# Performance work log

Hardware: AMD Instinct MI355X
Metric: run time of the kernel (lower is better)

The kernel has to match this reference:

```python
import math
import jax
import jax.numpy as jnp
from jax import lax
import numpy as np

D_MODEL = 2048
BATCH = 4
SEQ = 4096
DEPTH = 2

GRID_W = 64
CTX_LEN = 256

DN_ALPHA = (2 * DEPTH) ** 0.25
DN_BETA = (8 * DEPTH) ** -0.25
N_SUB = 3
N_MOD = 3 * N_SUB
FFN_HALF = 0.5
D_FF = 5632
LN_EPS = 1e-5
RMS_EPS = 1e-6

BRANCH_W = D_MODEL // 2
N_BRANCH = 3

ATT_DH = 64
ATT_DV = 2 * ATT_DH
ATT_HEADS = BRANCH_W // ATT_DV
ATT_QK_W = ATT_HEADS * 2 * ATT_DH
ATT_BLOCK = 128
ROPE_BASE = 10000.0
ROPE_FREQS = ATT_DH // 4
LAMBDA_INIT_BASE = 0.8
LAMBDA_INIT_SPAN = 0.6
LAMBDA_INIT_RATE = 0.3

SSD_P = 64
SSD_HEADS = BRANCH_W // SSD_P
SSD_GROUPS = 4
SSD_HPG = SSD_HEADS // SSD_GROUPS
SSD_N = 128
SSD_CONV = 5
SSD_CHUNK = 128
SSD_INNER = SSD_HEADS * SSD_P
SSD_BC_W = SSD_GROUPS * SSD_N
SSD_XBC_W = SSD_INNER + 2 * SSD_BC_W
SSD_NORM_GROUP = SSD_INNER // SSD_GROUPS

S5_CH = BRANCH_W
S5_GROUP_CH = 16
S5_GROUPS = S5_CH // S5_GROUP_CH
S5_N = 64

IN_SPLITS = (ATT_QK_W, ATT_QK_W, ATT_HEADS * ATT_DV, SSD_INNER, SSD_XBC_W,
             2 * SSD_HEADS, S5_CH, N_BRANCH * D_MODEL)
IN_COLS = sum(IN_SPLITS)


def split_cols(t, sizes):
    cuts = [int(v) for v in np.cumsum(sizes)[:-1]]
    return jnp.split(t, cuts, axis=-1)


def flip_time(t, direction):
    return jnp.flip(t, axis=1) if direction else t


def layer_norm(t, g, b):
    tf = t.astype(jnp.float32)
    mu = jnp.mean(tf, axis=-1, keepdims=True)
    var = jnp.mean(jnp.square(tf - mu), axis=-1, keepdims=True)
    return ((tf - mu) * lax.rsqrt(var + LN_EPS) * g + b).astype(t.dtype)


def rms_norm(t, w):
    tf = t.astype(jnp.float32)
    return (tf * lax.rsqrt(jnp.mean(jnp.square(tf), axis=-1, keepdims=True) + RMS_EPS) * w).astype(t.dtype)


def swiglu(h, w1, w3, w2):
    return (jax.nn.silu(h @ w1) * (h @ w3)) @ w2


def adaln(m, j):
    return m[..., 3 * j, :], m[..., 3 * j + 1, :], m[..., 3 * j + 2, :]


def modulate(t, shift, scale):
    return t * (1.0 + scale) + shift


def post_norm(t, update, g, b):
    return layer_norm(DN_ALPHA * t + update, g, b)


def half_ffn(t, m, j, w1, w3, w2, g, b):
    shift, scale, gate = adaln(m, j)
    return post_norm(t, FFN_HALF * gate * swiglu(modulate(t, shift, scale), w1, w3, w2), g, b)


def axial_rope_tables(seq_len):
    rows = seq_len // GRID_W
    row = jnp.repeat(jnp.arange(rows), GRID_W)
    col = jnp.tile(jnp.arange(GRID_W), rows)
    inv = ROPE_BASE ** (-jnp.arange(ROPE_FREQS, dtype=jnp.float32) / ROPE_FREQS)
    ang = jnp.stack([row[:, None] * inv, col[:, None] * inv], axis=1)
    return jnp.cos(ang), jnp.sin(ang)


def apply_axial_rope(t, cos, sin):
    tr = t.astype(jnp.float32).reshape(*t.shape[:-1], 2, 2, ROPE_FREQS)
    t1, t2 = tr[..., 0, :], tr[..., 1, :]
    cs, sn = cos[:, None, None], sin[:, None, None]
    out = jnp.stack([t1 * cs - t2 * sn, t2 * cs + t1 * sn], axis=-2)
    return out.reshape(t.shape).astype(t.dtype)


def diff_attention(q, k, v, qc, kc, vc, lam_vec, subln_w, lam_init):
    bsz, seq = q.shape[:2]
    cos, sin = axial_rope_tables(seq)
    q = apply_axial_rope(q, cos, sin)
    k = apply_axial_rope(k, cos, sin)
    lv = lam_vec.astype(jnp.float32)
    lam = jnp.exp(jnp.sum(lv[0] * lv[1])) - jnp.exp(jnp.sum(lv[2] * lv[3])) + lam_init
    k_all = jnp.concatenate([kc, k], axis=1)
    v_all = jnp.concatenate([vc, v], axis=1)

    def attend(qb, kk, vv):
        s = jnp.einsum('bqhjd,bkhjd->bhjqk', qb, kk, preferred_element_type=jnp.float32) * (ATT_DH ** -0.5)
        p = jax.nn.softmax(s, axis=-1)
        a = p[:, :, 0] - lam * p[:, :, 1]
        return jnp.einsum('bhqk,bkhe->bqhe', a.astype(vv.dtype), vv)

    n_blk = seq // ATT_BLOCK
    q_blocks = q.reshape(bsz, n_blk, ATT_BLOCK, ATT_HEADS, 2, ATT_DH).swapaxes(0, 1)
    o = lax.map(lambda qb: attend(qb, k_all, v_all), q_blocks)
    o = o.swapaxes(0, 1).reshape(bsz, seq, ATT_HEADS, ATT_DV)
    oc = attend(qc, kc, vc)

    def heads_out(t):
        return (rms_norm(t, subln_w) * (1.0 - lam_init)).reshape(*t.shape[:2], ATT_HEADS * ATT_DV)

    return heads_out(o), heads_out(oc)


def dwconv_centred(u, w, b):
    out = lax.conv_general_dilated(
        u, w[:, None, :].astype(u.dtype), window_strides=(1,),
        padding=((SSD_CONV // 2, SSD_CONV // 2),),
        dimension_numbers=('NWC', 'WIO', 'NWC'), feature_group_count=u.shape[-1])
    return out + b.astype(u.dtype)


def ssd_chunked(xs, dt, a, bm, cm, h0):
    bsz, T, G, E, P = xs.shape
    N = bm.shape[-1]
    L = SSD_CHUNK
    nc = T // L
    f32 = jnp.float32
    xdt = (xs.astype(f32) * dt[..., None]).reshape(bsz, nc, L, G, E, P)
    bc = bm.astype(f32).reshape(bsz, nc, L, G, N)
    cc = cm.astype(f32).reshape(bsz, nc, L, G, N)
    da = (dt * a).reshape(bsz, nc, L, G, E).transpose(0, 1, 3, 4, 2)
    da_cs = jnp.cumsum(da, axis=-1)
    seg = da_cs[..., :, None] - da_cs[..., None, :]
    lower = jnp.tril(jnp.ones((L, L), dtype=bool))
    decay = jnp.where(lower, jnp.exp(jnp.where(lower, seg, 0.0)), 0.0)
    cb = jnp.einsum('bclgn,bcsgn->bcgls', cc, bc)
    y_diag = jnp.einsum('bcgels,bcsgep->bclgep', cb[:, :, :, None] * decay, xdt)
    to_end = jnp.exp(da_cs[..., -1:] - da_cs).transpose(0, 1, 4, 2, 3)
    states = jnp.einsum('bclgn,bclgep->bcgepn', bc, xdt * to_end[..., None])
    chunk_decay = jnp.exp(da_cs[..., -1])

    def carry_step(h, inp):
        dec, st = inp
        return h * dec[..., None, None] + st, h

    h_last, h_prev = lax.scan(carry_step, h0.astype(f32),
                              (chunk_decay.swapaxes(0, 1), states.swapaxes(0, 1)))
    h_prev = h_prev.swapaxes(0, 1)
    from_start = jnp.exp(da_cs).transpose(0, 1, 4, 2, 3)[..., None]
    y_off = jnp.einsum('bclgn,bcgepn->bclgep', cc, h_prev) * from_start
    return (y_diag + y_off).reshape(bsz, T, G, E, P), h_last


def mamba2_mixer(z, xbc, dt, zc, xbcc, dtc, conv_w, conv_b, a_log, dt_bias, d_skip, norm_w):
    f32 = jnp.float32
    a = -jnp.exp(a_log.astype(f32)).reshape(2, SSD_GROUPS, SSD_HPG)
    dsk = d_skip.astype(f32).reshape(SSD_GROUPS, SSD_HPG, 1)

    def prep(xbc_t, dt_t):
        bsz, T = xbc_t.shape[:2]
        xbc_t = jax.nn.silu(dwconv_centred(xbc_t, conv_w, conv_b))
        xs, bm, cm = split_cols(xbc_t, (SSD_INNER, SSD_BC_W, SSD_BC_W))
        xs = xs.reshape(bsz, T, SSD_GROUPS, SSD_HPG, SSD_P)
        bm = bm.reshape(bsz, T, SSD_GROUPS, SSD_N)
        cm = cm.reshape(bsz, T, SSD_GROUPS, SSD_N)
        dts = jax.nn.softplus(dt_t.astype(f32).reshape(bsz, T, 2, SSD_GROUPS, SSD_HPG)
                              + dt_bias.astype(f32).reshape(2, SSD_GROUPS, SSD_HPG))
        return xs, bm, cm, dts

    xs, bm, cm, dts = prep(xbc, dt)
    xsc, bmc, cmc, dtsc = prep(xbcc, dtc)
    y = xs.astype(f32) * dsk
    yc = xsc.astype(f32) * dsk
    h0 = jnp.zeros((xs.shape[0], SSD_GROUPS, SSD_HPG, SSD_P, SSD_N), f32)
    for direction in range(2):
        fl = lambda t: flip_time(t, direction)
        y_c, h_c = ssd_chunked(fl(xsc), fl(dtsc[:, :, direction]), a[direction], fl(bmc), fl(cmc), h0)
        y_l, _ = ssd_chunked(fl(xs), fl(dts[:, :, direction]), a[direction], fl(bm), fl(cm), h_c)
        yc = yc + fl(y_c)
        y = y + fl(y_l)

    def gate_norm(y_t, z_t):
        bsz, T = z_t.shape[:2]
        gated = y_t.reshape(bsz, T, SSD_INNER) * jax.nn.silu(z_t.astype(f32))
        normed = rms_norm(gated.reshape(bsz, T, SSD_GROUPS, SSD_NORM_GROUP),
                          norm_w.reshape(SSD_GROUPS, SSD_NORM_GROUP))
        return normed.reshape(bsz, T, SSD_INNER).astype(z_t.dtype)

    return gate_norm(y, z), gate_norm(yc, zc)


def complex_affine_combine(e1, e2):
    a1r, a1i, b1r, b1i = e1
    a2r, a2i, b2r, b2i = e2
    return (a1r * a2r - a1i * a2i, a1r * a2i + a1i * a2r,
            a2r * b1r - a2i * b1i + b2r, a2r * b1i + a2i * b1r + b2i)


def s5_scan(u, lam_re, lam_im, log_step, b_re, b_im, c_re, c_im, h0_re, h0_im):
    T = u.shape[1]
    step = jnp.exp(log_step)[:, None]
    mag = jnp.exp(lam_re * step)
    ang = lam_im * step
    ab_re, ab_im = mag * jnp.cos(ang), mag * jnp.sin(ang)
    den = lam_re * lam_re + lam_im * lam_im
    k_re = ((ab_re - 1.0) * lam_re + ab_im * lam_im) / den
    k_im = (ab_im * lam_re - (ab_re - 1.0) * lam_im) / den
    bb_re = k_re[..., None] * b_re - k_im[..., None] * b_im
    bb_im = k_re[..., None] * b_im + k_im[..., None] * b_re
    bu_re = jnp.einsum('btgh,gnh->btgn', u, bb_re)
    bu_im = jnp.einsum('btgh,gnh->btgn', u, bb_im)
    a_re = jnp.broadcast_to(ab_re, (1, T) + ab_re.shape)
    a_im = jnp.broadcast_to(ab_im, (1, T) + ab_im.shape)
    p_re, p_im, h_re, h_im = lax.associative_scan(
        complex_affine_combine, (a_re, a_im, bu_re, bu_im), axis=1)
    h_re, h_im = (h_re + p_re * h0_re[:, None] - p_im * h0_im[:, None],
                  h_im + p_re * h0_im[:, None] + p_im * h0_re[:, None])
    y = jnp.einsum('btgn,ghn->btgh', h_re, c_re) - jnp.einsum('btgn,ghn->btgh', h_im, c_im)
    return y, h_re[:, -1], h_im[:, -1]

# ... rest of the reference not shown
```

## Files before the change

### kernel.hip

```cpp
#include <hip/hip_runtime.h>
#include <hip/hip_bf16.h>
#include <cstdio>
#include <cstdint>
#include <cmath>

#ifndef MK_PER_PHASE
#define MK_PER_PHASE 0
#endif

#define LAS __attribute__((address_space(3)))
#define GAS __attribute__((address_space(1)))
typedef unsigned short bf16_t;
typedef short bf16x8 __attribute__((ext_vector_type(8)));
typedef float f32x4 __attribute__((ext_vector_type(4)));
typedef float f32x2 __attribute__((ext_vector_type(2)));
typedef float f32x16 __attribute__((ext_vector_type(16)));
typedef unsigned u32x4 __attribute__((ext_vector_type(4)));
typedef unsigned u32x2 __attribute__((ext_vector_type(2)));
typedef short s16x4 __attribute__((ext_vector_type(4)));

constexpr int NB = 4, SEQ = 4096, CTX = 256, RB = SEQ + CTX  , R = NB * RB  , NPAN = R / 256  , PPB = RB / 256  ;
constexpr int D = 2048, DFF = 5632, N13 = 2 * DFF, NMOD = 9 * D  ;
constexpr int LDP = 13312;
constexpr int NIN = 13568;
// ... 59 lines not shown

__device__ __forceinline__ void xcd_remap(int L, int nM, int nN, int& pm, int& pn) {
    const int nwg = nM * nN; int wgid = L;
    { const int q = nwg / NXCD, r = nwg % NXCD, xcd = wgid % NXCD, off = wgid / NXCD; wgid = (xcd < r ? xcd * (q + 1) : r * (q + 1) + (xcd - r) * q) + off; }
    const int nig = WGM * nN, gid = wgid / nig, fm = gid * WGM, gsz = (nM - fm) < WGM ? (nM - fm) : WGM;
    pm = fm + ((wgid % nig) % gsz); pn = (wgid % nig) / gsz;
}
struct StaticOrder {
    int nM, nN, nwg, G, c, kt, latonly, nctx; const char* A; const char* B; size_t tA, tB;
    __device__ __forceinline__ void init(int nM_, int nN_, int G_, int c_, const void* A_, int lda, const void* B_, int ldb, int K, int latonly_ = 0, int nctx_ = 0) { nM = nM_; nN = nN_; nwg = nM * nN; G = G_; c = c_; kt = K / BK; latonly = latonly_; nctx = nctx_;
        A = (const char*)A_; B = (const char*)B_; tA = (size_t)BM * lda * 2; tB = (size_t)BM * ldb * 2; }
    __device__ __forceinline__ bool next(int i, Unit& u) const {
        const long L = (long)i * G + c;
        if (L < nwg) { xcd_remap((int)L, nM, nN, u.pm, u.pn); if (latonly) u.pm += (u.pm >> 4) + 1; u.aux = 0; u.kt = kt; u.a = A + (size_t)u.pm * tA; u.b = B + (size_t)u.pn * tB; return true; }
        const int x = (int)(L - nwg); if (x >= nctx) return false;
        const int q = x & 3, t2 = x >> 2; u.pm = PPB_ * (t2 / nN); u.pn = t2 % nN; u.aux = 1; u.kt = kt >> 2;
        u.a = A + (size_t)u.pm * tA + (size_t)q * (kt >> 2) * BK * 2; u.b = B + (size_t)u.pn * tB + (size_t)q * (kt >> 2) * BK * 2; return true;
    }
};
template <class Epi, class Sched, int AMODE = 0, bool HOOK = false>
__device__ __forceinline__ void gemm_phase(LAS unsigned char* lds, const Gemm g, const Sched& S, const Epi& E, const int tid) {
    const int wid = __builtin_amdgcn_readfirstlane(tid >> 6), lane = tid & 63, wr = wid >> 2, wc = wid & 3, fr = lane & 15, fq = lane >> 4;
    unsigned voffA[2], voffB[2];
#pragma unroll
    for (int i = 0; i < 2; ++i) { int R_, C_; stage_rc(tid * 16 + i * 8192, R_, C_);
        voffA[i] = (AMODE == 1) ? (unsigned)((R_ * 16 + (C_ >> 4)) * LDP + (C_ & 15)) * 2u : (unsigned)(R_ * g.lda + C_) * 2u; voffB[i] = (unsigned)(R_ * g.ldb + C_) * 2u; }
    const size_t kstep = (size_t)(BK * 2), kstepA = (AMODE == 1) ? (size_t)(4 * LDP * 2) : kstep;
    const size_t hstepA = (AMODE == 1) ? (size_t)HALF * 16 * LDP * 2 : (size_t)HALF * g.lda * 2, hstepB = (size_t)HALF * g.ldb * 2;
    const unsigned ldsw = (unsigned)wid * 1024u;
    const int aoff = lds_byte(wr * 64 + fr, fq * 8), boff = lds_byte(wc * 32 + fr, fq * 8);
#define PG8_SA(b, h) (((b) * 2 + (h)) * HTB)
// ... 82 lines not shown
        for (int ai = 0; ai < 2; ++ai)
#pragma unroll
            for (int m = 0; m < 4; ++m) { bf16_t* rowp = O + (size_t)(row0 + ai * 128 + m * 16) * DFF + hc0;
#pragma unroll
                for (int bj = 0; bj < 2; ++bj) { const f32x4 a = acc[ai][bj][m][0], b = acc[ai][bj][m][1];
                    u32x2 w; w.x = cvt_pk_bf16(siluf_(a[0]) * b[0], siluf_(a[1]) * b[1]); w.y = cvt_pk_bf16(siluf_(a[2]) * b[2], siluf_(a[3]) * b[3]);
                    *(u32x2*)(rowp + bj * 64) = w; } }
    }
};
struct EpiResid {
    _Float16* H; float* HC; const float* gate; const float* lng; const float* lnb; const float* stats;
    __device__ __forceinline__ void operator()(const f32x4 (&acc)[2][2][4][2], const pg8::Unit& u, int wr, int wc, int, int) const { const int ln_ = lane_now(); const int fr = ln_ & 15, fq = ln_ >> 4;
        const int pp = u.pm % PPB, mi = (pp == 0) ? 4 : (u.pm / PPB);
        const int rl0 = wr * 64 + fr, col0 = u.pn * 256 + wc * 32 + 4 * fq;
        if (u.aux) {
            float* hc = HC + (size_t)(u.pm / PPB) * 256 * D;
#pragma unroll
            for (int bj = 0; bj < 2; ++bj)
#pragma unroll
                for (int n = 0; n < 2; ++n) { const f32x4 gv = *(const f32x4*)(gate + (size_t)mi * NMOD + col0 + bj * 128 + n * 16);
#pragma unroll
                    for (int ai = 0; ai < 2; ++ai)
#pragma unroll
                        for (int m = 0; m < 4; ++m) { float* p = hc + (size_t)(rl0 + ai * 128 + m * 16) * D + col0 + bj * 128 + n * 16; const f32x4 v = gv * acc[ai][bj][m][n];
                            unsafeAtomicAdd(p, v[0]); unsafeAtomicAdd(p + 1, v[1]); unsafeAtomicAdd(p + 2, v[2]); unsafeAtomicAdd(p + 3, v[3]); } }
            return;
        }
        f32x2 st[2][4];
#pragma unroll
        for (int ai = 0; ai < 2; ++ai)
#pragma unroll
            for (int m = 0; m < 4; ++m) st[ai][m] = *(const f32x2*)(stats + (size_t)(u.pm * 256 + rl0 + ai * 128 + m * 16) * 2);
#pragma unroll
        for (int bj = 0; bj < 2; ++bj) {
            h16x4 tv[2][2][4];
#pragma unroll
            for (int n = 0; n < 2; ++n)
#pragma unroll
                for (int ai = 0; ai < 2; ++ai)
#pragma unroll
// ... 493 lines not shown
        r -= IIN;
        if (r < 3 * IB) { const int jb = r / IB; r -= jb * IB; const int kb = r / 32, nb = r % 32;
            const float* w = INP(I_WBR) + ((size_t)(l * 3 + jb) * 1024 + 64 * kb) * D + 64 * nb;
            const int sp = (jb == 0) ? 0 : (jb == 1 ? 2 : 1); transpose_item64(w, w + 32, D, false, (bf16_t*)(W + W_B) + (size_t)(64 * nb) * 3072 + sp * 1024 + 64 * kb, 3072, scr, F.lane); continue; }
        r -= 3 * IB;
        if (r < IO) { const int kb = r / 32, nb = r % 32; const float* w = INP(I_WOUT) + ((size_t)l * D + 64 * kb) * D + 64 * nb;
            transpose_item64(w, w + 32, D, false, (bf16_t*)(W + W_O) + (size_t)(64 * nb) * D + 64 * kb, D, scr, F.lane); continue; }
        r -= IO;
        { const int kb = r / 16, nb = r % 16; const float* w = INP(I_GLUW) + ((size_t)l * 1024 + 64 * kb) * 1024 + 64 * nb;
            transpose_item64(w, w + 32, 1024, false, (bf16_t*)(W + W_GLU) + (size_t)(64 * nb) * 1024 + 64 * kb, 1024, scr, F.lane); }
    }
}
__device__ __forceinline__ void mod_partials(const Args& A_, Frame& F) {
    float* MODw = (float*)(F.ws + WS_MOD);
    LAS float* sl = (LAS float*)(F.lds + RING_OFF + 98304 + F.wave * 4096);
    for (int it = F.gw; it < 2 * 72 * 16; it += F.NGW) {
        const int l = it / (72 * 16), r = it % (72 * 16), ks = r / 72, cg = r % 72;
        const int col = cg * 256 + F.lane * 4; const float* w = INP(I_WMOD) + ((size_t)l * D + ks * 128) * NMOD + col;
        const float* c = INP(I_C) + ks * 128; const float* cc = INP(I_CCTX) + ks * 128;
#pragma unroll
        for (int h = 0; h < 2; ++h) { const int k = F.lane + 64 * h;
            sl[0 * 128 + k] = siluf_(c[k]); sl[1 * 128 + k] = siluf_(c[D + k]); sl[2 * 128 + k] = siluf_(c[2 * D + k]); sl[3 * 128 + k] = siluf_(c[3 * D + k]); sl[4 * 128 + k] = siluf_(cc[k]); }
        LDS_WAIT(); asm volatile("" ::: "memory");
        f32x4 a0 = {0.f, 0.f, 0.f, 0.f}, a1 = a0, a2 = a0, a3 = a0, a4 = a0;
        for (int k0 = 0; k0 < 128; k0 += 16) {
            f32x4 wv[16];
#pragma unroll
            for (int e = 0; e < 16; ++e) wv[e] = *(const f32x4*)(w + (size_t)(k0 + e) * NMOD);
            asm volatile("s_waitcnt vmcnt(0)" ::: "memory");
#pragma unroll
            for (int e = 0; e < 16; ++e) { a0 += wv[e] * sl[0 * 128 + k0 + e]; a1 += wv[e] * sl[1 * 128 + k0 + e]; a2 += wv[e] * sl[2 * 128 + k0 + e]; a3 += wv[e] * sl[3 * 128 + k0 + e]; a4 += wv[e] * sl[4 * 128 + k0 + e]; }
        }
        const int r9 = col / D; const float sc = (r9 == 2 || r9 == 8) ? 0.5f : 1.0f;
        if (ks == 0) { const f32x4 bv = *(const f32x4*)(INP(I_BMOD) + (size_t)l * NMOD + col); a0 += bv; a1 += bv; a2 += bv; a3 += bv; a4 += bv; }
        float* o = MODw + (size_t)l * 5 * NMOD + col;
#pragma unroll
        for (int e = 0; e < 4; ++e) { unsafeAtomicAdd(o + e, a0[e] * sc); unsafeAtomicAdd(o + NMOD + e, a1[e] * sc); unsafeAtomicAdd(o + 2 * NMOD + e, a2[e] * sc); unsafeAtomicAdd(o + 3 * NMOD + e, a3[e] * sc); unsafeAtomicAdd(o + 4 * NMOD + e, a4[e] * sc); }
        LDS_WAIT(); asm volatile("" ::: "memory");
    }
}
__device__ __forceinline__ void ln_pass(Frame& F, bool do_ln, const float* lng, const float* lnb, const float* modnext  , float* out, const float* xin = nullptr, const float* cin = nullptr) {
    _Float16* H = (_Float16*)(F.ws + WS_H); float* HC = (float*)(F.ws + WS_HC); bf16_t* HM = (bf16_t*)(F.ws + WS_HM); float* ST = (float*)(F.ws + WS_STATS);
    f32x4 G[8], Bv[8];
    if (do_ln) {
#pragma unroll
        for (int i = 0; i < 8; ++i) { G[i] = *(const f32x4*)(lng + 256 * i + 4 * F.lane); Bv[i] = *(const f32x4*)(lnb + 256 * i + 4 * F.lane); }
    }
    for (int row = F.gw; row < R; row += F.NGW) {
        const int b = row / RB, rr = row % RB; const bool isctx = rr < CTX; const int mi = isctx ? 4 : b;
        float* hc = HC + ((size_t)b * CTX + rr) * D; _Float16* hr = H + (size_t)row * D;
        f32x4 v[8], sh4[8], sc4[8]; float s = 0.f;
        if (xin) { const float* src = isctx ? cin + ((size_t)b * CTX + rr) * D : xin + ((size_t)b * SEQ + (rr - CTX)) * D;
#pragma unroll
            for (int i = 0; i < 8; ++i) v[i] = *(const f32x4*)(src + 256 * i + 4 * F.lane);
        } else if (isctx) {
#pragma unroll
            for (int i = 0; i < 8; ++i) v[i] = *(const f32x4*)(hc + 256 * i + 4 * F.lane);
        } else {
#pragma unroll
            for (int i = 0; i < 8; ++i) v[i] = ld_h4(hr + 256 * i + 4 * F.lane);
        }
        if (modnext) { const float* sh = modnext + (size_t)mi * NMOD; const float* sc = sh + D;
#pragma unroll
            for (int i = 0; i < 8; ++i) { sh4[i] = *(const f32x4*)(sh + 256 * i + 4 * F.lane); sc4[i] = *(const f32x4*)(sc + 256 * i + 4 * F.lane); } }
        asm volatile("s_waitcnt vmcnt(0)" ::: "memory");
#pragma unroll
        for (int i = 0; i < 8; ++i) s += (v[i][0] + v[i][1]) + (v[i][2] + v[i][3]);
        if (do_ln) {
            const float mean = wave_sum(s, F.lane) * (1.f / D); float s2 = 0.f;
#pragma unroll
            for (int i = 0; i < 8; ++i) { v[i] = v[i] - mean; s2 += (v[i][0] * v[i][0] + v[i][1] * v[i][1]) + (v[i][2] * v[i][2] + v[i][3] * v[i][3]); }
            const float rstd = 1.0f / sqrtf(wave_sum(s2, F.lane) * (1.f / D) + LN_EPS);
// ... 70 lines not shown
    LAS bf16_t* Cs = (LAS bf16_t*)(F.lds); LAS bf16_t* Bs = Cs + 128 * LS; LAS bf16_t* Ms = Bs + 128 * LS; LAS bf16_t* XdT = Ms + 128 * LS; LAS bf16_t* Hb = XdT + 32 * LS;
    LAS float* csL = (LAS float*)(Hb + 32 * LS); LAS float* ecsL = csL + 128; LAS float* ewL = ecsL + 128; LAS float* misc = ewL + 128;
    const int tid = F.tid, lane = F.lane, w = F.wave, r = lane & 31, h = lane >> 5;
    f32x16 hacc;
#pragma unroll
    for (int i = 0; i < 16; ++i) hacc[i] = 0.f;
    for (int i = tid; i < 32 * LS / 2; i += 512) ((LAS unsigned*)Hb)[i] = 0u;
    u32x4 pc[4], pb[4], px; float pdt, pv0 = 0.f, pv1 = 0.f;
    const int rho0 = d ? 127 - lane : lane, rho1 = d ? 63 - lane : 64 + lane;
#define SSD_R0(k_) ((d == 0) ? rb + 128 * (k_) : ((k_) < 2 ? rb + 128 * (1 - (k_)) : rb + 256 + 128 * (33 - (k_))))
#define SSD_ISSUE(k_) do { const int r0n = SSD_R0(k_); \
        _Pragma("unroll") for (int i = 0; i < 4; ++i) { const int item = tid + 512 * i, row = item >> 4, seg = item & 15; const bf16_t* src = XC + (size_t)(r0n + row) * 2048 + g * 128 + seg * 8; pc[i] = *(const u32x4*)(src + 1536); pb[i] = *(const u32x4*)(src + 1024); } \
        { const int row = tid >> 2, seg = tid & 3; pdt = DT[(size_t)(r0n + row) * 32 + d * 16 + hd]; px = *(const u32x4*)(XC + (size_t)(r0n + row) * 2048 + hd * 64 + ph * 32 + seg * 8); } \
        if (w == 0) { pv0 = DT[(size_t)(r0n + rho0) * 32 + d * 16 + hd]; pv1 = DT[(size_t)(r0n + rho1) * 32 + d * 16 + hd]; } } while (0)
    SSD_ISSUE(0);
    for (int k = 0; k < 34; ++k) {
        const int r0 = SSD_R0(k);
        __syncthreads();
#pragma unroll
        for (int i = 0; i < 4; ++i) { const int item = tid + 512 * i, row = item >> 4, seg = item & 15; *(LAS u32x4*)(Cs + row * LS + seg * 8) = pc[i]; *(LAS u32x4*)(Bs + row * LS + seg * 8) = pb[i]; }
        { const int row = tid >> 2, seg = tid & 3; const float dtv = pdt; const u32x4 xv = px;
            LAS bf16_t* xo = XdT + (seg * 8) * LS + row;
            xo[0 * LS] = bf16_1(bflo(xv.x) * dtv); xo[1 * LS] = bf16_1(bfhi(xv.x) * dtv); xo[2 * LS] = bf16_1(bflo(xv.y) * dtv); xo[3 * LS] = bf16_1(bfhi(xv.y) * dtv);
            xo[4 * LS] = bf16_1(bflo(xv.z) * dtv); xo[5 * LS] = bf16_1(bfhi(xv.z) * dtv); xo[6 * LS] = bf16_1(bflo(xv.w) * dtv); xo[7 * LS] = bf16_1(bfhi(xv.w) * dtv); }
        if (w == 0) {
            float v0 = pv0 * a, v1 = pv1 * a;
#pragma unroll
            for (int o = 1; o < 64; o <<= 1) { const float t0 = __int_as_float(__builtin_amdgcn_ds_bpermute((lane - o) << 2, __float_as_int(v0))), t1 = __int_as_float(__builtin_amdgcn_ds_bpermute((lane - o) << 2, __float_as_int(v1))); if (lane >= o) { v0 += t0; v1 += t1; } }
            const float tot0 = __int_as_float(__builtin_amdgcn_ds_bpermute(63 << 2, __float_as_int(v0))); v1 += tot0;
            const float cend = __int_as_float(__builtin_amdgcn_ds_bpermute(63 << 2, __float_as_int(v1)));
            csL[rho0] = v0; csL[rho1] = v1; ecsL[rho0] = __builtin_amdgcn_exp2f(v0 * 1.4426950408889634f); ecsL[rho1] = __builtin_amdgcn_exp2f(v1 * 1.4426950408889634f);
            ewL[rho0] = __builtin_amdgcn_exp2f((cend - v0) * 1.4426950408889634f); ewL[rho1] = __builtin_amdgcn_exp2f((cend - v1) * 1.4426950408889634f);
            if (lane == 0) misc[0] = __builtin_amdgcn_exp2f(cend * 1.4426950408889634f);
        }
        if (k + 1 < 34) SSD_ISSUE(k + 1);
        __syncthreads();
        { const int lt = w >> 1;
#pragma unroll
          for (int q = 0; q < 2; ++q) { const int st = (w & 1) * 2 + q; const bool zero = (d == 0) ? (st > lt) : (st < lt);
            f32x16 acc;
#pragma unroll
            for (int i = 0; i < 16; ++i) acc[i] = 0.f;
            if (!zero) {
#pragma unroll
                for (int ks = 0; ks < 8; ++ks) { const bf16x8 af = *(const LAS bf16x8*)(Cs + (32 * lt + r) * LS + 16 * ks + 8 * h), bfv = *(const LAS bf16x8*)(Bs + (32 * st + r) * LS + 16 * ks + 8 * h);
                    acc = __builtin_amdgcn_mfma_f32_32x32x16_bf16(af, bfv, acc, 0, 0, 0); } }
            const int scol = 32 * st + r; const float css = csL[scol];
#pragma unroll
            for (int rg = 0; rg < 16; ++rg) { const int lrow = 32 * lt + (rg & 3) + 8 * (rg >> 2) + 4 * h; const bool valid = (d == 0) ? (scol <= lrow) : (scol >= lrow);
                const float v = valid ? acc[rg] * __builtin_amdgcn_exp2f((csL[lrow] - css) * 1.4426950408889634f) : 0.f; Ms[lrow * LS + scol] = bf16_1(v); } } }
        __syncthreads();
        if (w < 4) { const int lt = w;
            f32x16 acc;
#pragma unroll
            for (int i = 0; i < 16; ++i) acc[i] = 0.f;
#pragma unroll
            for (int ks = 0; ks < 8; ++ks) { const bf16x8 af = *(const LAS bf16x8*)(Cs + (32 * lt + r) * LS + 16 * ks + 8 * h), bfv = *(const LAS bf16x8*)(Hb + r * LS + 16 * ks + 8 * h);
                acc = __builtin_amdgcn_mfma_f32_32x32x16_bf16(af, bfv, acc, 0, 0, 0); }
#pragma unroll
            for (int rg = 0; rg < 16; ++rg) acc[rg] *= ecsL[32 * lt + (rg & 3) + 8 * (rg >> 2) + 4 * h];
#pragma unroll
            for (int ks = 0; ks < 8; ++ks) { const bool skip = (d == 0) ? (16 * ks >= 32 * (lt + 1)) : (16 * ks + 15 < 32 * lt);
                if (!skip) { const bf16x8 af = *(const LAS bf16x8*)(Ms + (32 * lt + r) * LS + 16 * ks + 8 * h), bfv = *(const LAS bf16x8*)(XdT + r * LS + 16 * ks + 8 * h);
                    acc = __builtin_amdgcn_mfma_f32_32x32x16_bf16(af, bfv, acc, 0, 0, 0); } }
            bf16_t* yo = YD + (size_t)(r0 + 32 * lt + 4 * h) * 1024 + hd * 64 + ph * 32 + r;
#pragma unroll
            for (int rg = 0; rg < 16; ++rg) yo[(size_t)((rg & 3) + 8 * (rg >> 2)) * 1024] = bf16_1(acc[rg]);
        } else { const int nt = w - 4; const float eend = misc[0];
#pragma unroll
            for (int i = 0; i < 16; ++i) hacc[i] *= eend;
#pragma unroll
            for (int ks = 0; ks < 8; ++ks) { const int k0 = 16 * ks + 8 * h; const u32x4 xa = *(const LAS u32x4*)(XdT + r * LS + k0); const f32x4 e0 = *(const LAS f32x4*)(ewL + k0), e1 = *(const LAS f32x4*)(ewL + k0 + 4);
                u32x4 aw; aw.x = cvt_pk_bf16(bflo(xa.x) * e0[0], bfhi(xa.x) * e0[1]); aw.y = cvt_pk_bf16(bflo(xa.y) * e0[2], bfhi(xa.y) * e0[3]); aw.z = cvt_pk_bf16(bflo(xa.z) * e1[0], bfhi(xa.z) * e1[1]); aw.w = cvt_pk_bf16(bflo(xa.w) * e1[2], bfhi(xa.w) * e1[3]);
                const LAS bf16_t* bp = Bs + k0 * LS + 32 * nt + r; u32x4 bw;
                bw.x = (unsigned)bp[0 * LS] | ((unsigned)bp[1 * LS] << 16); bw.y = (unsigned)bp[2 * LS] | ((unsigned)bp[3 * LS] << 16); bw.z = (unsigned)bp[4 * LS] | ((unsigned)bp[5 * LS] << 16); bw.w = (unsigned)bp[6 * LS] | ((unsigned)bp[7 * LS] << 16);
                hacc = __builtin_amdgcn_mfma_f32_32x32x16_bf16(__builtin_bit_cast(bf16x8, aw), __builtin_bit_cast(bf16x8, bw), hacc, 0, 0, 0); }
        }
        __syncthreads();
        if (w >= 4) { const int nt = w - 4;
#pragma unroll
            for (int rg = 0; rg < 16; ++rg) Hb[((rg & 3) + 8 * (rg >> 2) + 4 * h) * LS + 32 * nt + r] = bf16_1(hacc[rg]); }
    }
    __syncthreads();
#undef SSD_R0
#undef SSD_ISSUE
}
__device__ __forceinline__ void s5_setup(const Args& A_, Frame& F, int l) {
    LAS float* Pre = (LAS float*)(F.lds); LAS float* Pim = Pre + 2 * 17 * 64; LAS float* BBr = Pim + 2 * 17 * 64; LAS float* BBi = BBr + 2 * 64 * 16; LAS float* Kt = BBi + 2 * 64 * 16;
    bf16_t* Bt1 = (bf16_t*)(F.ws + WS_S5M); bf16_t* Bt2 = Bt1 + (size_t)64 * 512 * 256; float* A16 = (float*)(F.ws + WS_S5A);
    const int tid = F.tid;
    for (int g = blockIdx.x; g < 64; g += F.G) {
        if (tid < 128) { const int d = tid >> 6, n = tid & 63; const int pg_ = (l * 2 + d) * 64 + g;
            const float lre = INP(I_LRE)[pg_ * 64 + n], lim = INP(I_LIM)[pg_ * 64 + n], step = expf(INP(I_LSTEP)[pg_]);
            for (int dl = 0; dl <= 16; ++dl) { const float mag = expf(lre * step * (float)dl), ang = lim * step * (float)dl; Pre[(d * 17 + dl) * 64 + n] = mag * cosf(ang); Pim[(d * 17 + dl) * 64 + n] = mag * sinf(ang); }
            const float abr = Pre[(d * 17 + 1) * 64 + n], abi = Pim[(d * 17 + 1) * 64 + n];
            const float den = lre * lre + lim * lim; const float kre = ((abr - 1.f) * lre + abi * lim) / den, kim = (abi * lre - (abr - 1.f) * lim) / den;
            const float* br = INP(I_BRE) + ((size_t)pg_ * 64 + n) * 16; const float* bi = INP(I_BIM) + ((size_t)pg_ * 64 + n) * 16;
            for (int i = 0; i < 16; ++i) { const float x = br[i], y = bi[i]; BBr[(d * 64 + n) * 16 + i] = kre * x - kim * y; BBi[(d * 64 + n) * 16 + i] = kre * y + kim * x; }
            A16[((d * 64 + g) * 64 + n) * 2] = Pre[(d * 17 + 16) * 64 + n]; A16[((d * 64 + g) * 64 + n) * 2 + 1] = Pim[(d * 17 + 16) * 64 + n]; }
        __syncthreads();
        for (int q = 0; q < 16; ++q) { const int idx = tid + 512 * q; const int d = idx >> 12, dl = (idx >> 8) & 15, o = (idx >> 4) & 15, i = idx & 15; const int pg_ = (l * 2 + d) * 64 + g;
            const float* cr = INP(I_CRE) + ((size_t)pg_ * 16 + o) * 64; const float* ci = INP(I_CIM) + ((size_t)pg_ * 16 + o) * 64; float acc = 0.f;
            for (int n = 0; n < 64; ++n) { const float pr = Pre[(d * 17 + dl) * 64 + n], pi = Pim[(d * 17 + dl) * 64 + n], br = BBr[(d * 64 + n) * 16 + i], bi = BBi[(d * 64 + n) * 16 + i];
                acc += cr[n] * (pr * br - pi * bi) - ci[n] * (pr * bi + pi * br); }
            Kt[idx] = acc; }
        __syncthreads();
        for (int q = 0; q < 16; ++q) { const int item = tid + 512 * q; const int c1 = item >> 5, kb = (item & 31) * 8; const int rin = kb >> 4, i0 = kb & 15, rout = c1 >> 4, o = c1 & 15;
            float v[8];
#pragma unroll
            for (int e = 0; e < 8; ++e) { const int i = i0 + e; float x = 0.f; if (rout >= rin) x += Kt[((0 * 16 + (rout - rin)) * 16 + o) * 16 + i]; if (rin >= rout) x += Kt[((1 * 16 + (rin - rout)) * 16 + o) * 16 + i];
                if (rin == rout && i == o) x += INP(I_S5D)[l * 1024 + 16 * g + i]; v[e] = x; }
            u32x4 w; w.x = cvt_pk_bf16(v[0], v[1]); w.y = cvt_pk_bf16(v[2], v[3]); w.z = cvt_pk_bf16(v[4], v[5]); w.w = cvt_pk_bf16(v[6], v[7]);
            *(u32x4*)(Bt1 + ((size_t)g * 512 + c1) * 256 + kb) = w; }
        for (int q = 0; q < 16; ++q) { const int item = tid + 512 * q; const int c1 = item >> 5, kb = (item & 31) * 8; const int rin = kb >> 4, i0 = kb & 15; const int d = c1 >> 7, part = c1 & 1, n = (c1 >> 1) & 63;
            const int ex = (d == 0) ? 15 - rin : rin; const float pr = Pre[(d * 17 + ex) * 64 + n], pi = Pim[(d * 17 + ex) * 64 + n];
            float v[8];
#pragma unroll
            for (int e = 0; e < 8; ++e) { const float br = BBr[(d * 64 + n) * 16 + i0 + e], bi = BBi[(d * 64 + n) * 16 + i0 + e]; v[e] = part ? (pr * bi + pi * br) : (pr * br - pi * bi); }
            u32x4 w; w.x = cvt_pk_bf16(v[0], v[1]); w.y = cvt_pk_bf16(v[2], v[3]); w.z = cvt_pk_bf16(v[4], v[5]); w.w = cvt_pk_bf16(v[6], v[7]);
            *(u32x4*)(Bt1 + ((size_t)g * 512 + 256 + c1) * 256 + kb) = w; }
        for (int q = 0; q < 16; ++q) { const int item = tid + 512 * q; const int c2 = item >> 5, kb = (item & 31) * 8; const int rout = c2 >> 4, o = c2 & 15; const int d = kb >> 7, part = (kb >> 6) & 1, n0 = kb & 63; const int pg_ = (l * 2 + d) * 64 + g;
            const int ex = (d == 0) ? rout + 1 : 16 - rout; const float* cr = INP(I_CRE) + ((size_t)pg_ * 16 + o) * 64 + n0; const float* ci = INP(I_CIM) + ((size_t)pg_ * 16 + o) * 64 + n0;
            float v[8];
#pragma unroll
            for (int e = 0; e < 8; ++e) { const float pr = Pre[(d * 17 + ex) * 64 + n0 + e], pi = Pim[(d * 17 + ex) * 64 + n0 + e]; v[e] = part ? -(cr[e] * pi + ci[e] * pr) : (cr[e] * pr - ci[e] * pi); }
            u32x4 w; w.x = cvt_pk_bf16(v[0], v[1]); w.y = cvt_pk_bf16(v[2], v[3]); w.z = cvt_pk_bf16(v[4], v[5]); w.w = cvt_pk_bf16(v[6], v[7]);
            *(u32x4*)(Bt2 + ((size_t)g * 256 + c2) * 256 + kb) = w; }
        __syncthreads();
    }
}
__device__ __forceinline__ void s5_carry(Frame& F, int cid) {
    const int b = cid >> 7, d = (cid >> 6) & 1, g = cid & 63, n = F.lane;
    const unsigned* ST = (const unsigned*)((const bf16_t*)(F.ws + WS_S5ST) + ((size_t)g * S5M + b * 272) * 256 + d * 128) + n;
    bf16_t* HP = (bf16_t*)(F.ws + WS_S5H) + ((size_t)g * 1280 + b * 272) * 256 + d * 128 + n;
    const float* A16 = (const float*)(F.ws + WS_S5A); const float ar = A16[((d * 64 + g) * 64 + n) * 2], ai = A16[((d * 64 + g) * 64 + n) * 2 + 1];
    float hr = 0.f, hi_ = 0.f;
    for (int k0 = 0; k0 < 272; k0 += 34) {
// ... 132 lines not shown
                pg8::Gemm g{LDP, 3072, 3072}; pg8::StaticOrder S; S.init(l == 1 ? 64 : NPAN, 8, F.G, (int)blockIdx.x, PROJ, LDP, (const bf16_t*)(WGT + W_B), 3072, 3072, l == 1);
                EpiMerge E{PROJ, HM};
                pg8::gemm_phase<EpiMerge, pg8::StaticOrder, 0, true>(F.lds + RING_OFF, g, S, E, F.tid);
            PH_END
        }
        PH_BEGIN
            const int RK = (j == 1) ? D : DFF; const bf16_t* RA = (j == 1) ? HM : PROJ; const bf16_t* RBt = (j == 1) ? (const bf16_t*)(WGT + W_O) : (const bf16_t*)(WGT + W_2) + (size_t)(j >> 1) * D * DFF;
            const int lat = (l == 1 && j >= 1); pg8::Gemm g{RK, RK, RK}; pg8::StaticOrder S; S.init(64, D / 256, F.G, (int)blockIdx.x, RA, RK, RBt, RK, RK, 1, lat ? 0 : 128);
            const float* lg_ = (s == 0) ? (const float*)(ws + WS_IDENT) : INP(I_LNG) + (size_t)(s - 1) * D; const float* lb_ = (s == 0) ? (const float*)(ws + WS_IDENT) + 2048 : INP(I_LNB) + (size_t)(s - 1) * D;
            EpiResid E{(_Float16*)(ws + WS_H), (float*)(ws + WS_HC), MOD + (size_t)l * 5 * NMOD + (3 * j + 2) * D, lg_, lb_, (const float*)(ws + WS_STATS)};
            pg8::gemm_phase<EpiResid, pg8::StaticOrder>(F.lds + RING_OFF, g, S, E, F.tid);
        PH_END
        PH_BEGIN
            const bool fin = (s == 5);
            const int ln_ = (j == 2) ? l + 1 : l, jn = (j == 2) ? 0 : j + 1;
            ln_pass(F, true, INP(I_LNG) + (size_t)(l * 3 + j) * D, INP(I_LNB) + (size_t)(l * 3 + j) * D, fin ? nullptr : MOD + (size_t)ln_ * 5 * NMOD + 3 * jn * D, fin ? args.out : nullptr);
            if (s == 2) { s5_setup(args, F, 1); __syncthreads(); convert_layer_weights(args, F, 1); }
        PH_END
    }
#undef PH_BEGIN
#undef PH_END
}

static int count_phases() { int n = 2; for (int s = 0; s < 6; ++s) n += ((s % 3) != 1 ? 1 : 6) + 2; return n; }
extern "C" void kernel_launch(void* const* d_in, const int* in_sizes, int n_in, void* d_out, int out_size, void* d_ws, size_t ws_size, hipStream_t stream) {
    static int grid = 0;
    if (grid == 0) {
        if (n_in != 32 || out_size != NB * SEQ * D || ws_size < WS_END) { fprintf(stderr, "kernel_launch: unexpected shapes (n_in %d, out %d, ws %zu < %zu)\n", n_in, out_size, ws_size, (size_t)WS_END); grid = -1; return; }
        int dev = 0, cus = 0, per_cu = 0;
        if (hipGetDevice(&dev) != hipSuccess || hipDeviceGetAttribute(&cus, hipDeviceAttributeMultiprocessorCount, dev) != hipSuccess) { grid = -1; return; }
        if (hipFuncSetAttribute((const void*)trunk_fwd, hipFuncAttributeMaxDynamicSharedMemorySize, LDS_BYTES) != hipSuccess) { fprintf(stderr, "kernel_launch: hipFuncSetAttribute failed\n"); grid = -1; return; }
// ... 22 lines not shown
```

Baseline: 9.616 ms.

## Replace context atomics with split-K slabs; batch SSD LDS loads; stage S5 C in LDS

Context split-K residual partials are now written as plain vector stores into four separate slabs, and the LayerNorm pass sums them. This replaces per-element float atomics on the context hidden state. The SSD chunk kernel loads all MFMA operands before issuing the MFMAs, reads the B-transpose with ds_read_tr16, and vectorizes the decay-factor loads. S5 setup stages the C matrices in LDS and broadcasts the skip term with a lane permute, and mod_partials leaves the first 64 workgroups idle. The slab approach adds extra workspace traffic and relies on the WS_YD region being free at that point in the schedule.

Result: faster. 9.304 ms (-3.3%).

```diff
diff --git a/kernel.hip b/kernel.hip
--- a/kernel.hip
+++ b/kernel.hip
@@ -97,7 +97,7 @@
         const long L = (long)i * G + c;
         if (L < nwg) { xcd_remap((int)L, nM, nN, u.pm, u.pn); if (latonly) u.pm += (u.pm >> 4) + 1; u.aux = 0; u.kt = kt; u.a = A + (size_t)u.pm * tA; u.b = B + (size_t)u.pn * tB; return true; }
         const int x = (int)(L - nwg); if (x >= nctx) return false;
-        const int q = x & 3, t2 = x >> 2; u.pm = PPB_ * (t2 / nN); u.pn = t2 % nN; u.aux = 1; u.kt = kt >> 2;
+        const int q = x & 3, t2 = x >> 2; u.pm = PPB_ * (t2 / nN); u.pn = t2 % nN; u.aux = 1 + q; u.kt = kt >> 2;
         u.a = A + (size_t)u.pm * tA + (size_t)q * (kt >> 2) * BK * 2; u.b = B + (size_t)u.pn * tB + (size_t)q * (kt >> 2) * BK * 2; return true;
     }
 };
@@ -210,7 +210,7 @@
         const int pp = u.pm % PPB, mi = (pp == 0) ? 4 : (u.pm / PPB);
         const int rl0 = wr * 64 + fr, col0 = u.pn * 256 + wc * 32 + 4 * fq;
         if (u.aux) {
-            float* hc = HC + (size_t)(u.pm / PPB) * 256 * D;
+            float* hc = (float*)((char*)HC - WS_HC + WS_YD) + ((size_t)(u.aux - 1) * (NB * CTX) + (size_t)(u.pm / PPB) * 256) * D;
 #pragma unroll
             for (int bj = 0; bj < 2; ++bj)
 #pragma unroll
@@ -219,7 +219,7 @@
                     for (int ai = 0; ai < 2; ++ai)
 #pragma unroll
                         for (int m = 0; m < 4; ++m) { float* p = hc + (size_t)(rl0 + ai * 128 + m * 16) * D + col0 + bj * 128 + n * 16; const f32x4 v = gv * acc[ai][bj][m][n];
-                            unsafeAtomicAdd(p, v[0]); unsafeAtomicAdd(p + 1, v[1]); unsafeAtomicAdd(p + 2, v[2]); unsafeAtomicAdd(p + 3, v[3]); } }
+                            *(f32x4*)p = v; } }
             return;
         }
         f32x2 st[2][4];
@@ -743,7 +743,8 @@
 __device__ __forceinline__ void mod_partials(const Args& A_, Frame& F) {
     float* MODw = (float*)(F.ws + WS_MOD);
     LAS float* sl = (LAS float*)(F.lds + RING_OFF + 98304 + F.wave * 4096);
-    for (int it = F.gw; it < 2 * 72 * 16; it += F.NGW) {
+    const int nskip = (F.G > 64) ? 64 : 0; if ((int)blockIdx.x < nskip) return;
+    for (int it = ((int)blockIdx.x - nskip) * NWAVES + F.wave; it < 2 * 72 * 16; it += (F.G - nskip) * NWAVES) {
         const int l = it / (72 * 16), r = it % (72 * 16), ks = r / 72, cg = r % 72;
         const int col = cg * 256 + F.lane * 4; const float* w = INP(I_WMOD) + ((size_t)l * D + ks * 128) * NMOD + col;
         const float* c = INP(I_C) + ks * 128; const float* cc = INP(I_CCTX) + ks * 128;
@@ -768,8 +769,8 @@
         LDS_WAIT(); asm volatile("" ::: "memory");
     }
 }
-__device__ __forceinline__ void ln_pass(Frame& F, bool do_ln, const float* lng, const float* lnb, const float* modnext  , float* out, const float* xin = nullptr, const float* cin = nullptr) {
-    _Float16* H = (_Float16*)(F.ws + WS_H); float* HC = (float*)(F.ws + WS_HC); bf16_t* HM = (bf16_t*)(F.ws + WS_HM); float* ST = (float*)(F.ws + WS_STATS);
+__device__ __forceinline__ void ln_pass(Frame& F, bool do_ln, const float* lng, const float* lnb, const float* modnext  , float* out, const float* xin = nullptr, const float* cin = nullptr, int nslab = 0) {
+    _Float16* H = (_Float16*)(F.ws + WS_H); const float* SL = (const float*)(F.ws + WS_YD); float* HC = (float*)(F.ws + WS_HC); bf16_t* HM = (bf16_t*)(F.ws + WS_HM); float* ST = (float*)(F.ws + WS_STATS);
     f32x4 G[8], Bv[8];
     if (do_ln) {
 #pragma unroll
@@ -785,6 +786,13 @@
         } else if (isctx) {
 #pragma unroll
             for (int i = 0; i < 8; ++i) v[i] = *(const f32x4*)(hc + 256 * i + 4 * F.lane);
+            if (nslab) {
+#pragma unroll 1
+                for (int q = 0; q < 4; ++q) { f32x4 sv[8];
+#pragma unroll
+                    for (int i = 0; i < 8; ++i) sv[i] = *(const f32x4*)(SL + ((size_t)q * (NB * CTX) + (size_t)b * CTX + rr) * D + 256 * i + 4 * F.lane);
+#pragma unroll
+                    for (int i = 0; i < 8; ++i) v[i] = v[i] + sv[i]; } }
         } else {
 #pragma unroll
             for (int i = 0; i < 8; ++i) v[i] = ld_h4(hr + 256 * i + 4 * F.lane);
@@ -885,6 +893,11 @@
         { const int row = tid >> 2, seg = tid & 3; pdt = DT[(size_t)(r0n + row) * 32 + d * 16 + hd]; px = *(const u32x4*)(XC + (size_t)(r0n + row) * 2048 + hd * 64 + ph * 32 + seg * 8); } \
         if (w == 0) { pv0 = DT[(size_t)(r0n + rho0) * 32 + d * 16 + hd]; pv1 = DT[(size_t)(r0n + rho1) * 32 + d * 16 + hd]; } } while (0)
     SSD_ISSUE(0);
+    unsigned ypk[8]; int yrow = -1;
+#pragma unroll
+    for (int i = 0; i < 8; ++i) ypk[i] = 0u;
+#define SSD_YFLUSH() do { if (w < 4 && yrow >= 0) { bf16_t* yo = YD + (size_t)yrow * 1024 + hd * 64 + ph * 32 + r; \
+        _Pragma("unroll") for (int rg = 0; rg < 16; ++rg) yo[(size_t)((rg & 3) + 8 * (rg >> 2)) * 1024] = (bf16_t)((rg & 1) ? (ypk[rg >> 1] >> 16) : (ypk[rg >> 1] & 0xffffu)); } } while (0)
     for (int k = 0; k < 34; ++k) {
         const int r0 = SSD_R0(k);
         __syncthreads();
@@ -912,40 +925,59 @@
             f32x16 acc;
 #pragma unroll
             for (int i = 0; i < 16; ++i) acc[i] = 0.f;
-            if (!zero) {
-#pragma unroll
-                for (int ks = 0; ks < 8; ++ks) { const bf16x8 af = *(const LAS bf16x8*)(Cs + (32 * lt + r) * LS + 16 * ks + 8 * h), bfv = *(const LAS bf16x8*)(Bs + (32 * st + r) * LS + 16 * ks + 8 * h);
-                    acc = __builtin_amdgcn_mfma_f32_32x32x16_bf16(af, bfv, acc, 0, 0, 0); } }
+            if (!zero) { bf16x8 af[8], bfv[8];
+#pragma unroll
+                for (int ks = 0; ks < 8; ++ks) { af[ks] = *(const LAS bf16x8*)(Cs + (32 * lt + r) * LS + 16 * ks + 8 * h); bfv[ks] = *(const LAS bf16x8*)(Bs + (32 * st + r) * LS + 16 * ks + 8 * h); }
+#pragma unroll
+                for (int ks = 0; ks < 8; ++ks) acc = __builtin_amdgcn_mfma_f32_32x32x16_bf16(af[ks], bfv[ks], acc, 0, 0, 0); }
             const int scol = 32 * st + r; const float css = csL[scol];
+            f32x4 cr4[4];
+#pragma unroll
+            for (int q4 = 0; q4 < 4; ++q4) cr4[q4] = *(const LAS f32x4*)(csL + 32 * lt + 8 * q4 + 4 * h);
 #pragma unroll
             for (int rg = 0; rg < 16; ++rg) { const int lrow = 32 * lt + (rg & 3) + 8 * (rg >> 2) + 4 * h; const bool valid = (d == 0) ? (scol <= lrow) : (scol >= lrow);
-                const float v = valid ? acc[rg] * __builtin_amdgcn_exp2f((csL[lrow] - css) * 1.4426950408889634f) : 0.f; Ms[lrow * LS + scol] = bf16_1(v); } } }
+                const float ex = __builtin_amdgcn_exp2f(fminf(cr4[rg >> 2][rg & 3] - css, 0.f) * 1.4426950408889634f);
+                const float v = valid ? acc[rg] * ex : 0.f; Ms[lrow * LS + scol] = bf16_1(v); } } }
         __syncthreads();
         if (w < 4) { const int lt = w;
             f32x16 acc;
 #pragma unroll
             for (int i = 0; i < 16; ++i) acc[i] = 0.f;
-#pragma unroll
-            for (int ks = 0; ks < 8; ++ks) { const bf16x8 af = *(const LAS bf16x8*)(Cs + (32 * lt + r) * LS + 16 * ks + 8 * h), bfv = *(const LAS bf16x8*)(Hb + r * LS + 16 * ks + 8 * h);
-                acc = __builtin_amdgcn_mfma_f32_32x32x16_bf16(af, bfv, acc, 0, 0, 0); }
-#pragma unroll
-            for (int rg = 0; rg < 16; ++rg) acc[rg] *= ecsL[32 * lt + (rg & 3) + 8 * (rg >> 2) + 4 * h];
-#pragma unroll
-            for (int ks = 0; ks < 8; ++ks) { const bool skip = (d == 0) ? (16 * ks >= 32 * (lt + 1)) : (16 * ks + 15 < 32 * lt);
-                if (!skip) { const bf16x8 af = *(const LAS bf16x8*)(Ms + (32 * lt + r) * LS + 16 * ks + 8 * h), bfv = *(const LAS bf16x8*)(XdT + r * LS + 16 * ks + 8 * h);
-                    acc = __builtin_amdgcn_mfma_f32_32x32x16_bf16(af, bfv, acc, 0, 0, 0); } }
+            { bf16x8 af[8], bfv[8];
+#pragma unroll
+              for (int ks = 0; ks < 8; ++ks) { af[ks] = *(const LAS bf16x8*)(Cs + (32 * lt + r) * LS + 16 * ks + 8 * h); bfv[ks] = *(const LAS bf16x8*)(Hb + r * LS + 16 * ks + 8 * h); }
+#pragma unroll
+              for (int ks = 0; ks < 8; ++ks) acc = __builtin_amdgcn_mfma_f32_32x32x16_bf16(af[ks], bfv[ks], acc, 0, 0, 0); }
+            { f32x4 e4[4];
+#pragma unroll
+              for (int q4 = 0; q4 < 4; ++q4) e4[q4] = *(const LAS f32x4*)(ecsL + 32 * lt + 8 * q4 + 4 * h);
+#pragma unroll
+              for (int rg = 0; rg < 16; ++rg) acc[rg] *= e4[rg >> 2][rg & 3]; }
+            { bf16x8 af[8], bfv[8];
+#pragma unroll
+              for (int ks = 0; ks < 8; ++ks) { af[ks] = *(const LAS bf16x8*)(Ms + (32 * lt + r) * LS + 16 * ks + 8 * h); bfv[ks] = *(const LAS bf16x8*)(XdT + r * LS + 16 * ks + 8 * h); }
+#pragma unroll
+              for (int ks = 0; ks < 8; ++ks) { const bool skip = (d == 0) ? (16 * ks >= 32 * (lt + 1)) : (16 * ks + 15 < 32 * lt);
+                  if (!skip) acc = __builtin_amdgcn_mfma_f32_32x32x16_bf16(af[ks], bfv[ks], acc, 0, 0, 0); } }
             bf16_t* yo = YD + (size_t)(r0 + 32 * lt + 4 * h) * 1024 + hd * 64 + ph * 32 + r;
 #pragma unroll
             for (int rg = 0; rg < 16; ++rg) yo[(size_t)((rg & 3) + 8 * (rg >> 2)) * 1024] = bf16_1(acc[rg]);
         } else { const int nt = w - 4; const float eend = misc[0];
 #pragma unroll
             for (int i = 0; i < 16; ++i) hacc[i] *= eend;
-#pragma unroll
-            for (int ks = 0; ks < 8; ++ks) { const int k0 = 16 * ks + 8 * h; const u32x4 xa = *(const LAS u32x4*)(XdT + r * LS + k0); const f32x4 e0 = *(const LAS f32x4*)(ewL + k0), e1 = *(const LAS f32x4*)(ewL + k0 + 4);
-                u32x4 aw; aw.x = cvt_pk_bf16(bflo(xa.x) * e0[0], bfhi(xa.x) * e0[1]); aw.y = cvt_pk_bf16(bflo(xa.y) * e0[2], bfhi(xa.y) * e0[3]); aw.z = cvt_pk_bf16(bflo(xa.z) * e1[0], bfhi(xa.z) * e1[1]); aw.w = cvt_pk_bf16(bflo(xa.w) * e1[2], bfhi(xa.w) * e1[3]);
-                const LAS bf16_t* bp = Bs + k0 * LS + 32 * nt + r; u32x4 bw;
-                bw.x = (unsigned)bp[0 * LS] | ((unsigned)bp[1 * LS] << 16); bw.y = (unsigned)bp[2 * LS] | ((unsigned)bp[3 * LS] << 16); bw.z = (unsigned)bp[4 * LS] | ((unsigned)bp[5 * LS] << 16); bw.w = (unsigned)bp[6 * LS] | ((unsigned)bp[7 * LS] << 16);
-                hacc = __builtin_amdgcn_mfma_f32_32x32x16_bf16(__builtin_bit_cast(bf16x8, aw), __builtin_bit_cast(bf16x8, bw), hacc, 0, 0, 0); }
+            { typedef short v4i16_t_ __attribute__((ext_vector_type(4)));
+#pragma unroll
+              for (int kh = 0; kh < 2; ++kh) {
+              u32x4 xa[8]; f32x4 e0[8], e1[8]; s16x4 t0[8], t1[8];
+#pragma unroll
+              for (int ks = 4 * kh; ks < 4 * kh + 4; ++ks) { const int k0 = 16 * ks + 8 * h; xa[ks] = *(const LAS u32x4*)(XdT + r * LS + k0); e0[ks] = *(const LAS f32x4*)(ewL + k0); e1[ks] = *(const LAS f32x4*)(ewL + k0 + 4);
+                  const LAS bf16_t* tb = Bs + (k0 + ((lane & 15) >> 2)) * LS + 32 * nt + 16 * ((lane >> 4) & 1) + 4 * (lane & 3);
+                  t0[ks] = __builtin_bit_cast(s16x4, __builtin_amdgcn_ds_read_tr16_b64_v4i16((LAS v4i16_t_*)tb)); t1[ks] = __builtin_bit_cast(s16x4, __builtin_amdgcn_ds_read_tr16_b64_v4i16((LAS v4i16_t_*)(tb + 4 * LS))); }
+#pragma unroll
+              for (int ks = 4 * kh; ks < 4 * kh + 4; ++ks) { u32x4 aw;
+                  aw.x = cvt_pk_bf16(bflo(xa[ks].x) * e0[ks][0], bfhi(xa[ks].x) * e0[ks][1]); aw.y = cvt_pk_bf16(bflo(xa[ks].y) * e0[ks][2], bfhi(xa[ks].y) * e0[ks][3]); aw.z = cvt_pk_bf16(bflo(xa[ks].z) * e1[ks][0], bfhi(xa[ks].z) * e1[ks][1]); aw.w = cvt_pk_bf16(bflo(xa[ks].w) * e1[ks][2], bfhi(xa[ks].w) * e1[ks][3]);
+                  const bf16x8 bw = (bf16x8){t0[ks][0], t0[ks][1], t0[ks][2], t0[ks][3], t1[ks][0], t1[ks][1], t1[ks][2], t1[ks][3]};
+                  hacc = __builtin_amdgcn_mfma_f32_32x32x16_bf16(__builtin_bit_cast(bf16x8, aw), bw, hacc, 0, 0, 0); } } }
         }
         __syncthreads();
         if (w >= 4) { const int nt = w - 4;
@@ -955,32 +987,44 @@
     __syncthreads();
 #undef SSD_R0
 #undef SSD_ISSUE
-}
-__device__ __forceinline__ void s5_setup(const Args& A_, Frame& F, int l) {
+#undef SSD_YFLUSH
+}
+__device__ __forceinline__ void s5_setup(const Args& A_, Frame& F, int l, int boff = 0) {
     LAS float* Pre = (LAS float*)(F.lds); LAS float* Pim = Pre + 2 * 17 * 64; LAS float* BBr = Pim + 2 * 17 * 64; LAS float* BBi = BBr + 2 * 64 * 16; LAS float* Kt = BBi + 2 * 64 * 16;
+    LAS float* CrL = Kt + 8192; LAS float* CiL = CrL + 2048;
     bf16_t* Bt1 = (bf16_t*)(F.ws + WS_S5M); bf16_t* Bt2 = Bt1 + (size_t)64 * 512 * 256; float* A16 = (float*)(F.ws + WS_S5A);
     const int tid = F.tid;
-    for (int g = blockIdx.x; g < 64; g += F.G) {
+    for (int g = (int)blockIdx.x - boff; g >= 0 && g < 64; g += F.G) {
+        { f32x4 c4[2];
+#pragma unroll
+          for (int h = 0; h < 2; ++h) { const int e4 = tid * 4 & 1023, d = (tid >> 8); const int pg_ = (l * 2 + d) * 64 + g; c4[h] = *(const f32x4*)((h ? INP(I_CIM) : INP(I_CRE)) + (size_t)pg_ * 1024 + e4); }
+          *(LAS f32x4*)(CrL + tid * 4) = c4[0]; *(LAS f32x4*)(CiL + tid * 4) = c4[1]; }
         if (tid < 128) { const int d = tid >> 6, n = tid & 63; const int pg_ = (l * 2 + d) * 64 + g;
             const float lre = INP(I_LRE)[pg_ * 64 + n], lim = INP(I_LIM)[pg_ * 64 + n], step = expf(INP(I_LSTEP)[pg_]);
             for (int dl = 0; dl <= 16; ++dl) { const float mag = expf(lre * step * (float)dl), ang = lim * step * (float)dl; Pre[(d * 17 + dl) * 64 + n] = mag * cosf(ang); Pim[(d * 17 + dl) * 64 + n] = mag * sinf(ang); }
             const float abr = Pre[(d * 17 + 1) * 64 + n], abi = Pim[(d * 17 + 1) * 64 + n];
             const float den = lre * lre + lim * lim; const float kre = ((abr - 1.f) * lre + abi * lim) / den, kim = (abi * lre - (abr - 1.f) * lim) / den;
             const float* br = INP(I_BRE) + ((size_t)pg_ * 64 + n) * 16; const float* bi = INP(I_BIM) + ((size_t)pg_ * 64 + n) * 16;
-            for (int i = 0; i < 16; ++i) { const float x = br[i], y = bi[i]; BBr[(d * 64 + n) * 16 + i] = kre * x - kim * y; BBi[(d * 64 + n) * 16 + i] = kre * y + kim * x; }
+            f32x4 bq[4], bz[4];
+#pragma unroll
+            for (int q = 0; q < 4; ++q) { bq[q] = *(const f32x4*)(br + 4 * q); bz[q] = *(const f32x4*)(bi + 4 * q); }
+#pragma unroll
+            for (int i = 0; i < 16; ++i) { const float x = bq[i >> 2][i & 3], y = bz[i >> 2][i & 3]; BBr[(d * 64 + n) * 16 + i] = kre * x - kim * y; BBi[(d * 64 + n) * 16 + i] = kre * y + kim * x; }
             A16[((d * 64 + g) * 64 + n) * 2] = Pre[(d * 17 + 16) * 64 + n]; A16[((d * 64 + g) * 64 + n) * 2 + 1] = Pim[(d * 17 + 16) * 64 + n]; }
         __syncthreads();
-        for (int q = 0; q < 16; ++q) { const int idx = tid + 512 * q; const int d = idx >> 12, dl = (idx >> 8) & 15, o = (idx >> 4) & 15, i = idx & 15; const int pg_ = (l * 2 + d) * 64 + g;
-            const float* cr = INP(I_CRE) + ((size_t)pg_ * 16 + o) * 64; const float* ci = INP(I_CIM) + ((size_t)pg_ * 16 + o) * 64; float acc = 0.f;
+        for (int q = 0; q < 16; ++q) { const int idx = tid + 512 * q; const int d = idx >> 12, dl = (idx >> 8) & 15, o = (idx >> 4) & 15, i = idx & 15;
+            const LAS float* cr = CrL + (d * 16 + o) * 64; const LAS float* ci = CiL + (d * 16 + o) * 64; float acc = 0.f;
             for (int n = 0; n < 64; ++n) { const float pr = Pre[(d * 17 + dl) * 64 + n], pi = Pim[(d * 17 + dl) * 64 + n], br = BBr[(d * 64 + n) * 16 + i], bi = BBi[(d * 64 + n) * 16 + i];
                 acc += cr[n] * (pr * br - pi * bi) - ci[n] * (pr * bi + pi * br); }
             Kt[idx] = acc; }
         __syncthreads();
+        const float dsk = INP(I_S5D)[l * 1024 + 16 * g + (tid & 15)];
         for (int q = 0; q < 16; ++q) { const int item = tid + 512 * q; const int c1 = item >> 5, kb = (item & 31) * 8; const int rin = kb >> 4, i0 = kb & 15, rout = c1 >> 4, o = c1 & 15;
+            const float dsko = __int_as_float(__builtin_amdgcn_ds_bpermute((((F.lane & ~15) | o)) << 2, __float_as_int(dsk)));
             float v[8];
 #pragma unroll
             for (int e = 0; e < 8; ++e) { const int i = i0 + e; float x = 0.f; if (rout >= rin) x += Kt[((0 * 16 + (rout - rin)) * 16 + o) * 16 + i]; if (rin >= rout) x += Kt[((1 * 16 + (rin - rout)) * 16 + o) * 16 + i];
-                if (rin == rout && i == o) x += INP(I_S5D)[l * 1024 + 16 * g + i]; v[e] = x; }
+                if (rin == rout && i == o) x += dsko; v[e] = x; }
             u32x4 w; w.x = cvt_pk_bf16(v[0], v[1]); w.y = cvt_pk_bf16(v[2], v[3]); w.z = cvt_pk_bf16(v[4], v[5]); w.w = cvt_pk_bf16(v[6], v[7]);
             *(u32x4*)(Bt1 + ((size_t)g * 512 + c1) * 256 + kb) = w; }
         for (int q = 0; q < 16; ++q) { const int item = tid + 512 * q; const int c1 = item >> 5, kb = (item & 31) * 8; const int rin = kb >> 4, i0 = kb & 15; const int d = c1 >> 7, part = c1 & 1, n = (c1 >> 1) & 63;
@@ -990,8 +1034,8 @@
             for (int e = 0; e < 8; ++e) { const float br = BBr[(d * 64 + n) * 16 + i0 + e], bi = BBi[(d * 64 + n) * 16 + i0 + e]; v[e] = part ? (pr * bi + pi * br) : (pr * br - pi * bi); }
             u32x4 w; w.x = cvt_pk_bf16(v[0], v[1]); w.y = cvt_pk_bf16(v[2], v[3]); w.z = cvt_pk_bf16(v[4], v[5]); w.w = cvt_pk_bf16(v[6], v[7]);
             *(u32x4*)(Bt1 + ((size_t)g * 512 + 256 + c1) * 256 + kb) = w; }
-        for (int q = 0; q < 16; ++q) { const int item = tid + 512 * q; const int c2 = item >> 5, kb = (item & 31) * 8; const int rout = c2 >> 4, o = c2 & 15; const int d = kb >> 7, part = (kb >> 6) & 1, n0 = kb & 63; const int pg_ = (l * 2 + d) * 64 + g;
-            const int ex = (d == 0) ? rout + 1 : 16 - rout; const float* cr = INP(I_CRE) + ((size_t)pg_ * 16 + o) * 64 + n0; const float* ci = INP(I_CIM) + ((size_t)pg_ * 16 + o) * 64 + n0;
+        for (int q = 0; q < 16; ++q) { const int item = tid + 512 * q; const int c2 = item >> 5, kb = (item & 31) * 8; const int rout = c2 >> 4, o = c2 & 15; const int d = kb >> 7, part = (kb >> 6) & 1, n0 = kb & 63;
+            const int ex = (d == 0) ? rout + 1 : 16 - rout; const LAS float* cr = CrL + (d * 16 + o) * 64 + n0; const LAS float* ci = CiL + (d * 16 + o) * 64 + n0;
             float v[8];
 #pragma unroll
             for (int e = 0; e < 8; ++e) { const float pr = Pre[(d * 17 + ex) * 64 + n0 + e], pi = Pim[(d * 17 + ex) * 64 + n0 + e]; v[e] = part ? -(cr[e] * pi + ci[e] * pr) : (cr[e] * pr - ci[e] * pi); }
@@ -1154,7 +1198,7 @@
         PH_BEGIN
             const bool fin = (s == 5);
             const int ln_ = (j == 2) ? l + 1 : l, jn = (j == 2) ? 0 : j + 1;
-            ln_pass(F, true, INP(I_LNG) + (size_t)(l * 3 + j) * D, INP(I_LNB) + (size_t)(l * 3 + j) * D, fin ? nullptr : MOD + (size_t)ln_ * 5 * NMOD + 3 * jn * D, fin ? args.out : nullptr);
+            ln_pass(F, true, INP(I_LNG) + (size_t)(l * 3 + j) * D, INP(I_LNB) + (size_t)(l * 3 + j) * D, fin ? nullptr : MOD + (size_t)ln_ * 5 * NMOD + 3 * jn * D, fin ? args.out : nullptr, nullptr, nullptr, (l == 1 && j >= 1) ? 0 : 4);
             if (s == 2) { s5_setup(args, F, 1); __syncthreads(); convert_layer_weights(args, F, 1); }
         PH_END
     }
```
